# Kernel optimization log

Hardware: AMD Instinct MI355X
Metric: run time of the kernel (lower is better)

The kernel has to match this reference:

```python
import jax, jax.numpy as jnp
from jax import lax

D_MODEL = 1024
BATCH = 4
SEQ = 4096
DEPTH = 2

GRID_W = 64
CTX_LEN = 256

RWKV_HEADS = 8
RWKV_HEAD_DIM = 64
RWKV_WIDTH = RWKV_HEADS * RWKV_HEAD_DIM
DECAY_LORA = 64
AAA_LORA = 64
GATE_LORA = 128
N_DIR = 2
GN_EPS = 64e-5

MLA_HEADS = 8
QK_NOPE = 64
QK_ROPE = 32
QK_HEAD = QK_NOPE + QK_ROPE
V_HEAD = 64
MLA_WIDTH = MLA_HEADS * V_HEAD
Q_LORA = 384
KV_LORA = 128
ROPE_AXIS = QK_ROPE // 2
ROPE_THETA = 10000.0
Q_BLOCK = 128

FNO_GROUPS = 8
FNO_GROUP_DIM = 64
FNO_WIDTH = FNO_GROUPS * FNO_GROUP_DIM

N_BRANCH = 3
N_RWKV_IN = 3 * RWKV_WIDTH + N_DIR * DECAY_LORA + N_DIR * AAA_LORA + GATE_LORA
N_MLA_IN = Q_LORA + KV_LORA + QK_ROPE
N_IN = N_RWKV_IN + N_MLA_IN + FNO_WIDTH + N_BRANCH * D_MODEL
IN_SPLITS = (N_RWKV_IN, N_RWKV_IN + N_MLA_IN, N_RWKV_IN + N_MLA_IN + FNO_WIDTH)
RWKV_SPLITS = (RWKV_WIDTH, 2 * RWKV_WIDTH, 3 * RWKV_WIDTH,
               3 * RWKV_WIDTH + N_DIR * DECAY_LORA,
               3 * RWKV_WIDTH + N_DIR * DECAY_LORA + N_DIR * AAA_LORA)

FFN_HIDDEN = ((8 * D_MODEL + 3 * 256 - 1) // (3 * 256)) * 256
RMS_EPS = 1e-6


def rms_norm(x, g):
    xf = x.astype(jnp.float32)
    y = xf * lax.rsqrt(jnp.mean(xf * xf, axis=-1, keepdims=True) + RMS_EPS)
    return (y * g.astype(jnp.float32)).astype(x.dtype)


def modulate(h, shift, scale):
    return h * (1.0 + scale) + shift


def centred_shift_mix(z, mu_prev, mu_next):
    z_prev = jnp.pad(z, ((0, 0), (1, 0), (0, 0)))[:, :-1]
    z_next = jnp.pad(z, ((0, 0), (0, 1), (0, 0)))[:, 1:]
    return z + (z_prev - z) * mu_prev + (z_next - z) * mu_next


def rwkv_features(z, p):
    z = centred_shift_mix(z, p["mu_prev"], p["mu_next"])
    B, T, _ = z.shape
    r, k, v, zw, za, zg = jnp.split(z, RWKV_SPLITS, axis=-1)
    heads = lambda t: t.reshape(B, T, RWKV_HEADS, RWKV_HEAD_DIM)
    dir_heads = lambda t: t.reshape(B, T, N_DIR, RWKV_HEADS, RWKV_HEAD_DIM)
    zw = jnp.tanh(zw.reshape(B, T, N_DIR, DECAY_LORA))
    w_log = -jax.nn.softplus(-(p["w0"] + jnp.einsum("btdr,drc->btdc", zw, p["w2"]))) - 0.5
    decay = jnp.exp(-jnp.exp(w_log.astype(jnp.float32)))
    a = jax.nn.sigmoid(p["a0"] + jnp.einsum("btdr,drc->btdc", za.reshape(B, T, N_DIR, AAA_LORA), p["a2"]))
    g = jax.nn.sigmoid(zg) @ p["g2"]
    kk = heads(k * p["k_k"]).astype(jnp.float32)
    kk = kk / jnp.maximum(jnp.sqrt(jnp.sum(kk * kk, axis=-1, keepdims=True)), 1e-12)
    k_dir = k[:, :, None, :] * (1.0 + (a - 1.0) * p["k_a"])
    b_dir = kk[:, :, None] * dir_heads(a).astype(jnp.float32)
    return dict(r=heads(r), v=heads(v), kk=kk, g=g, decay=dir_heads(decay), k=dir_heads(k_dir), b=b_dir)


def rwkv_scan(state0, f, d, reverse):
    seq = (f["r"], f["decay"][:, :, d], f["k"][:, :, d], f["v"], f["kk"], f["b"][:, :, d])
    xs = tuple(jnp.moveaxis(t.astype(jnp.float32), 1, 0) for t in seq)

    def step(S, inp):
        r_t, w_t, k_t, v_t, kk_t, b_t = inp
        sa = -jnp.einsum("bhvk,bhk->bhv", S, kk_t)
        S = S * w_t[:, :, None, :] + sa[..., None] * b_t[:, :, None, :] + v_t[..., None] * k_t[:, :, None, :]
        return S, jnp.einsum("bhvk,bhk->bhv", S, r_t)

    S, ys = lax.scan(step, state0, xs, reverse=reverse)
    return S, jnp.moveaxis(ys, 0, 1)


def rwkv_output(y, f, p):
    B, T = y.shape[:2]
    mu = jnp.mean(y, axis=-1, keepdims=True)
    var = jnp.mean(jnp.square(y - mu), axis=-1, keepdims=True)
    yn = ((y - mu) * lax.rsqrt(var + GN_EPS)).reshape(B, T, RWKV_WIDTH) * p["gn_w"] + p["gn_b"]
    k_sum = f["k"].sum(axis=2)
    bonus = jnp.sum(f["r"] * p["r_k"] * k_sum, axis=-1, keepdims=True) * f["v"]
    o = (yn + bonus.reshape(B, T, RWKV_WIDTH)) * f["g"]
    return o.astype(f["g"].dtype) @ p["w_rwkv_o"]


def axial_rope_angles(n_tokens):
    rows = n_tokens // GRID_W
    row = jnp.broadcast_to(jnp.arange(rows)[:, None], (rows, GRID_W)).reshape(-1).astype(jnp.float32)
    col = jnp.broadcast_to(jnp.arange(GRID_W)[None, :], (rows, GRID_W)).reshape(-1).astype(jnp.float32)
    inv_freq = ROPE_THETA ** (-jnp.arange(0, ROPE_AXIS, 2, dtype=jnp.float32) / ROPE_AXIS)
    return row[:, None] * inv_freq, col[:, None] * inv_freq


def rotate_half(t, ang):
    t1, t2 = jnp.split(t, 2, axis=-1)
    cos = jnp.cos(ang)[:, None, :].astype(t.dtype)
    sin = jnp.sin(ang)[:, None, :].astype(t.dtype)
    return jnp.concatenate([t1 * cos - t2 * sin, t2 * cos + t1 * sin], axis=-1)


def apply_axial_rope(t, angles):
    ang_row, ang_col = angles
    t_nope, t_row, t_col = jnp.split(t, (QK_NOPE, QK_NOPE + ROPE_AXIS), axis=-1)
    return jnp.concatenate([t_nope, rotate_half(t_row, ang_row), rotate_half(t_col, ang_col)], axis=-1)


def mla_qkv(z, p, angles):
    B, T, _ = z.shape
    c_q, c_kv, k_rope = jnp.split(z, (Q_LORA, Q_LORA + KV_LORA), axis=-1)
    q = (rms_norm(c_q, p["g_cq"]) @ p["w_uq"]).reshape(B, T, MLA_HEADS, QK_HEAD)
    kv = (rms_norm(c_kv, p["g_ckv"]) @ p["w_ukv"]).reshape(B, T, MLA_HEADS, QK_NOPE + V_HEAD)
    k_nope, v = jnp.split(kv, (QK_NOPE,), axis=-1)
    k = jnp.concatenate([k_nope, jnp.broadcast_to(k_rope[:, :, None, :], (B, T, MLA_HEADS, QK_ROPE))], axis=-1)
    q = rms_norm(q, p["g_qn"])
    k = rms_norm(k, p["g_kn"])
    if angles is not None:
        q = apply_axial_rope(q, angles)
        k = apply_axial_rope(k, angles)
    return q, k, v


def block_attention(q, k, v):
    B, T, H, Dk = q.shape
    scale = Dk ** -0.5
    qb = q.reshape(B, T // Q_BLOCK, Q_BLOCK, H, Dk).transpose(1, 0, 2, 3, 4)

    def one_block(q_blk):
        s = jnp.einsum("bqhd,bkhd->bhqk", q_blk, k).astype(jnp.float32) * scale
        pr = jax.nn.softmax(s, axis=-1)
        return jnp.einsum("bhqk,bkhd->bqhd", pr.astype(v.dtype), v)

    o = lax.map(one_block, qb)
    return o.transpose(1, 0, 2, 3, 4).reshape(B, T, H * v.shape[-1])


def fourier_mix(z):
    B, T, _ = z.shape
    zg = z.astype(jnp.float32).reshape(B, T, FNO_GROUPS, FNO_GROUP_DIM)
    y = jnp.fft.fft2(zg, axes=(1, 3), norm="ortho").real
    return y.reshape(B, T, FNO_WIDTH).astype(z.dtype)


def merge_branches(z_gate, a_o, b_o, c_o, w_out):
    B, T, _ = z_gate.shape
    g = jax.nn.sigmoid(z_gate.reshape(B, T, N_BRANCH, D_MODEL))
    return (g[:, :, 0] * a_o + g[:, :, 1] * b_o + g[:, :, 2] * c_o) @ w_out


def swiglu(h, w_in, w_out):
    gate, up = jnp.split(h @ w_in, 2, axis=-1)
    return (jax.nn.silu(gate) * up) @ w_out


def setup_inputs(seed: int = 0) -> dict:
    key = jax.random.key(seed)
    ks = iter(jax.random.split(key, 64))
    L, D = DEPTH, D_MODEL
    f32 = jnp.float32
    nrm = lambda shape, s: jax.random.normal(next(ks), shape, f32) * s
    uni = lambda shape, lo, hi: jax.random.uniform(next(ks), shape, f32, lo, hi)
    return {
        "x": nrm((BATCH, SEQ, D), 1.0),
        "c": nrm((BATCH, D), 1.0),
        "ctx": nrm((BATCH, CTX_LEN, D), 1.0),
        "c_ctx": nrm((D,), 1.0),
        "w_mod": nrm((L, D, 6 * D), 0.02),
        "b_mod": nrm((L, 6 * D), 0.01),
        "g_norm1": 1.0 + nrm((L, D), 0.02),
        "w_in": nrm((L, D, N_IN), D ** -0.5),
        "mu_prev": uni((L, N_RWKV_IN), 0.0, 0.5),
        "mu_next": uni((L, N_RWKV_IN), 0.0, 0.5),
        "w0": uni((L, N_DIR, RWKV_WIDTH), -5.0, 1.0),
        "w2": nrm((L, N_DIR, DECAY_LORA, RWKV_WIDTH), 0.1 * DECAY_LORA ** -0.5),
        "a0": nrm((L, N_DIR, RWKV_WIDTH), 0.1),
        "a2": nrm((L, N_DIR, AAA_LORA, RWKV_WIDTH), 0.5 * AAA_LORA ** -0.5),
        "k_k": 0.85 + nrm((L, RWKV_WIDTH), 0.02),
        "k_a": 1.0 + nrm((L, RWKV_WIDTH), 0.02),
        "r_k": nrm((L, RWKV_HEADS, RWKV_HEAD_DIM), 0.1),
        "g2": nrm((L, GATE_LORA, RWKV_WIDTH), GATE_LORA ** -0.5),
        "gn_w": 1.0 + nrm((L, RWKV_WIDTH), 0.02),
        "gn_b": nrm((L, RWKV_WIDTH), 0.02),
        "w_rwkv_o": nrm((L, RWKV_WIDTH, D), RWKV_WIDTH ** -0.5),
        "g_cq": 1.0 + nrm((L, Q_LORA), 0.02),
        "g_ckv": 1.0 + nrm((L, KV_LORA), 0.02),
        "w_uq": nrm((L, Q_LORA, MLA_HEADS * QK_HEAD), Q_LORA ** -0.5),
        "w_ukv": nrm((L, KV_LORA, MLA_HEADS * (QK_NOPE + V_HEAD)), KV_LORA ** -0.5),
        "g_qn": 1.0 + nrm((L, QK_HEAD), 0.02),
        "g_kn": 1.0 + nrm((L, QK_HEAD), 0.02),
        "w_mla_o": nrm((L, MLA_WIDTH, D), MLA_WIDTH ** -0.5),
        "w_fno": nrm((L, FNO_WIDTH, D), FNO_WIDTH ** -0.5),
        "w_out": nrm((L, D, D), D ** -0.5),
        "g_norm2": 1.0 + nrm((L, D), 0.02),
        "w_ffn_in": nrm((L, D, 2 * FFN_HIDDEN), D ** -0.5),
        "w_ffn_out": nrm((L, FFN_HIDDEN, D), FFN_HIDDEN ** -0.5),
    }


def reference(x, c, ctx, c_ctx, w_mod, b_mod, g_norm1, w_in, mu_prev, mu_next, w0, w2, a0, a2,
              k_k, k_a, r_k, g2, gn_w, gn_b, w_rwkv_o, g_cq, g_ckv, w_uq, w_ukv, g_qn, g_kn,
              w_mla_o, w_fno, w_out, g_norm2, w_ffn_in, w_ffn_out):
    layer_params = dict(w_mod=w_mod, b_mod=b_mod, g_norm1=g_norm1, w_in=w_in, mu_prev=mu_prev,
                        mu_next=mu_next, w0=w0, w2=w2, a0=a0, a2=a2, k_k=k_k, k_a=k_a, r_k=r_k,
                        g2=g2, gn_w=gn_w, gn_b=gn_b, w_rwkv_o=w_rwkv_o, g_cq=g_cq, g_ckv=g_ckv,
                        w_uq=w_uq, w_ukv=w_ukv, g_qn=g_qn, g_kn=g_kn, w_mla_o=w_mla_o, w_fno=w_fno,
                        w_out=w_out, g_norm2=g_norm2, w_ffn_in=w_ffn_in, w_ffn_out=w_ffn_out)
    B, S, _ = x.shape
    angles = axial_rope_angles(S)
    zero_state = jnp.zeros((B, RWKV_HEADS, RWKV_HEAD_DIM, RWKV_HEAD_DIM), jnp.float32)
    cs = ctx
    for layer in range(DEPTH):
        p = {name: arr[layer] for name, arr in layer_params.items()}
        last = layer == DEPTH - 1
        mod_x = [m[:, None, :] for m in jnp.split(jax.nn.silu(c) @ p["w_mod"] + p["b_mod"], 6, axis=-1)]
        mod_c = jnp.split(jax.nn.silu(c_ctx) @ p["w_mod"] + p["b_mod"], 6, axis=-1)

        hc = modulate(rms_norm(cs, p["g_norm1"]), mod_c[0], mod_c[1])
        hx = modulate(rms_norm(x, p["g_norm1"]), mod_x[0], mod_x[1])
        zr_c, zm_c, zf_c, zg_c = jnp.split(hc @ p["w_in"], IN_SPLITS, axis=-1)
        zr_x, zm_x, zf_x, zg_x = jnp.split(hx @ p["w_in"], IN_SPLITS, axis=-1)

        fc = rwkv_features(zr_c, p)
# ... rest of the reference not shown
```

## Files before the change

kernel.hip:

```cpp
#include <hip/hip_runtime.h>
#include <hip/hip_cooperative_groups.h>
#include <stdint.h>
#include <stdio.h>
namespace cg = cooperative_groups;

#ifndef SINGLE
#define SINGLE 1
#endif

#ifndef ONLYP
#define ONLYP -1
#endif
#define PON(x) (ONLYP < 0 || ONLYP == (x))

typedef unsigned short bf16_t;
typedef __attribute__((ext_vector_type(8))) short bf16x8;
typedef __attribute__((ext_vector_type(16))) float f32x16;
typedef __attribute__((ext_vector_type(4))) unsigned int u32x4;

#define NX 16384
#define NCX 1024
#define NTOK 17408
#define NPH 29
#define LDS_BYTES 77824

static constexpr size_t UU = 17825792ull;
static constexpr size_t OFF_HBUF = 0;
static constexpr size_t OFF_RKV = 2 * UU;
static constexpr size_t OFF_KK = 5 * UU;
static constexpr size_t OFF_ZR = 6 * UU;
static constexpr size_t OFF_LORA = 12 * UU + UU / 4;
static constexpr size_t OFF_LD = 6 * UU;
static constexpr size_t OFF_A = 8 * UU;
static constexpr size_t OFF_G = 10 * UU;
static constexpr size_t OFF_YF = 11 * UU;
static constexpr size_t OFF_YB = 12 * UU;
static constexpr size_t OFF_RWO = 5 * UU;
static constexpr size_t OFF_ZF = 2 * UU;
static constexpr size_t OFF_ZM = 3 * UU;
static constexpr size_t OFF_Q = 6 * UU;
static constexpr size_t OFF_K = 7 * UU + UU / 2;
static constexpr size_t OFF_VT = 9 * UU;
static constexpr size_t OFF_FFT1 = 10 * UU;
static constexpr size_t OFF_ATT = 12 * UU;
static constexpr size_t OFF_Y = 3 * UU;
static constexpr size_t OFF_M = 6 * UU;
static constexpr size_t OFF_ACT = 2 * UU;
static constexpr size_t OFF_WFFN = 9 * UU;
static constexpr size_t OFF_WMIX = 13 * UU;
static constexpr size_t WE_IN = 0;
static constexpr size_t WE_W2 = WE_IN + 6048ull * 1024;
static constexpr size_t WE_A2 = WE_W2 + 65536;
static constexpr size_t WE_G2 = WE_A2 + 65536;
static constexpr size_t WE_RO = WE_G2 + 65536;
static constexpr size_t WE_MO = WE_RO + 524288;
static constexpr size_t WE_FO = WE_MO + 524288;
static constexpr size_t WE_UQ = WE_FO + 1048576;
static constexpr size_t WE_UKV = WE_UQ + 294912;
static constexpr size_t WE_OUT = WE_UKV + 131072;
static constexpr size_t WE_END = WE_OUT + 1048576;
static constexpr size_t WF_IN = 0;
static constexpr size_t WF_OUT = 5632ull * 1024;
static constexpr size_t OFF_SMALL = OFF_WMIX + WE_END * 2;
static constexpr size_t OFF_CS = OFF_SMALL;
static constexpr size_t OFF_MOD = OFF_CS + 4194304;
static constexpr size_t OFF_TW = OFF_MOD + 245760;
static constexpr size_t OFF_F1 = OFF_TW + 32768;
static constexpr size_t OFF_F2 = OFF_F1 + 16384;
static constexpr size_t OFF_F256 = OFF_F2 + 32768;
static constexpr size_t OFF_ROPE = OFF_F256 + 262144;
static constexpr size_t OFF_BAR = OFF_ROPE + 524288;
static constexpr size_t OFF_END = OFF_BAR + 16384;

struct Cx {
  char* ws;
  float* out;
  int tid;
};

struct Params {
  const float* in[33];
  float* out;
  char* ws;
};

__device__ __forceinline__ float bf2f(bf16_t v) { return __uint_as_float(((uint32_t)v) << 16); }
typedef __bf16 bf16v2_t __attribute__((ext_vector_type(2)));
typedef float f32v2_t __attribute__((ext_vector_type(2)));
__device__ __forceinline__ uint32_t pack2(float a, float b) {
  f32v2_t v; v[0] = a; v[1] = b;
  return __builtin_bit_cast(uint32_t, __builtin_convertvector(v, bf16v2_t));
}
__device__ __forceinline__ bf16_t f2bf(float f) { return (bf16_t)(pack2(f, 0.f) & 0xffffu); }
__device__ __forceinline__ float lo16(uint32_t u) { return __uint_as_float(u << 16); }
__device__ __forceinline__ float hi16(uint32_t u) { return __uint_as_float(u & 0xffff0000u); }
__device__ __forceinline__ float sigmoidf_(float v) { return 1.f / (1.f + __expf(-v)); }
__device__ __forceinline__ int mod_row(int row) { return row < NX ? (row >> 12) : 4; }

#define XB_TMO      128
#define XB_XCNT(j)  (256  + 64 * (j))
#define XB_XSUB(j)  (1280 + 64 * (j))
#define XB_XGEN(j)  (2304 + 64 * (j))
#define XB_TOP      3328
#define XB_TOPGEN   3392
#define XCD_BAR_WORDS 3456
#define XB_SPIN_CAP (1u << 18)
#define LAS __attribute__((address_space(3)))

__device__ __forceinline__ unsigned xb_ld(unsigned* p)              { return __hip_atomic_load(p, __ATOMIC_RELAXED, __HIP_MEMORY_SCOPE_AGENT); }
__device__ __forceinline__ unsigned xb_add(unsigned* p, unsigned v) { return __hip_atomic_fetch_add(p, v, __ATOMIC_RELAXED, __HIP_MEMORY_SCOPE_AGENT); }
__device__ __forceinline__ unsigned xb_xcc_id() { return (unsigned)__builtin_amdgcn_s_getreg((3 << 11) | 20) & 0xFu; }
#define XB_SPIN(cond, bar) do { unsigned _sp = 0; while (cond) { __builtin_amdgcn_s_sleep(1); \
    if ((++_sp & 255u) == 0u) { if (xb_ld(&(bar)[XB_TMO])) break; if (_sp > XB_SPIN_CAP) { atomicAdd(&(bar)[XB_TMO], 1u); break; } } } } while (0)

struct XcdBarrier {
    unsigned* bar; unsigned x;
    volatile LAS unsigned* st;
};

__device__ __forceinline__ XcdBarrier xcd_barrier_post(unsigned* bar, volatile LAS unsigned* st) {
    XcdBarrier b; b.bar = bar; b.x = xb_xcc_id(); b.st = st;
    if (threadIdx.x == 0) (void)xb_add(&bar[XB_XCNT(b.x)], 1u);
    return b;
}
__device__ __forceinline__ void xcd_barrier_complete(unsigned* bar, unsigned x, unsigned& nloc, unsigned& nx) {
// ... 12 lines not shown

__device__ __forceinline__ void xcd_barrier(const XcdBarrier& b) {
    asm volatile("s_waitcnt vmcnt(0)" ::: "memory");
    __syncthreads();
    if (threadIdx.x == 0) {
        unsigned* bar = b.bar;
        __builtin_amdgcn_s_waitcnt(0);
        unsigned nloc = b.st[0], nx = b.st[1];
        if (nloc == 0u) { xcd_barrier_complete(bar, b.x, nloc, nx); b.st[0] = nloc; b.st[1] = nx; }
        const unsigned old = xb_add(&bar[XB_XSUB(b.x)], 1u);
        const unsigned gen = old / nloc;
        if (old + 1u == (gen + 1u) * nloc) {
            __builtin_amdgcn_fence(__ATOMIC_RELEASE, "agent");
            asm volatile("s_waitcnt vmcnt(0)" ::: "memory");
            const unsigned og = xb_add(&bar[XB_TOP], 1u);
            const unsigned tg = og / nx;
            if (og + 1u == (tg + 1u) * nx) xb_add(&bar[XB_TOPGEN], 1u);
            else XB_SPIN(xb_ld(&bar[XB_TOPGEN]) == tg, bar);
            __builtin_amdgcn_fence(__ATOMIC_ACQUIRE, "agent");
            xb_add(&bar[XB_XGEN(b.x)], 1u);
            asm volatile("s_waitcnt vmcnt(0)" ::: "memory");
        } else {
            XB_SPIN(xb_ld(&bar[XB_XGEN(b.x)]) == gen, bar);
            __builtin_amdgcn_fence(__ATOMIC_ACQUIRE, "agent");
            asm volatile("s_waitcnt vmcnt(0)" ::: "memory");
        }
    }
    __syncthreads();
}


template <int BM, int BN, int WGM, int WGN, bool TRB>
struct Gemm {
  static constexpr int WM = BM / WGM, WN = BN / WGN, MT = WM / 32, NTL = WN / 32;
  static constexpr int CA = BM * 8 / 256, CB = BN * 8 / 256;
  static constexpr int SA_ELEMS = BM * 72, SB_ELEMS = BN * 72;

  __device__ static __forceinline__ void zero(f32x16 (&acc)[MT][NTL]) {
#pragma unroll
    for (int i = 0; i < MT; ++i)
#pragma unroll
      for (int j = 0; j < NTL; ++j)
#pragma unroll
        for (int r = 0; r < 16; ++r) acc[i][j][r] = 0.f;
  }

  __device__ static __forceinline__ void run(const Cx& X, const bf16_t* __restrict__ A, int lda, const bf16_t* __restrict__ B, int ldb,
                                             int K, char* smem, f32x16 (&acc)[MT][NTL]) {
    const int tid = X.tid, lane = tid & 63, w = tid >> 6;
    const int wm = w / WGN, wn = w % WGN;
    bf16_t* sA = (bf16_t*)smem;
    bf16_t* sB = sA + 2 * SA_ELEMS;
    uint4 ra0, ra1, ra2, ra3, rb0, rb1, rb2 = make_uint4(0, 0, 0, 0), rb3 = make_uint4(0, 0, 0, 0);
    static_assert(CA == 4 && CB >= 2 && CB <= 4, "tile loader shape");
    const int nk = K >> 6;
#define LDA_(i, k0) (*(const uint4*)(A + (size_t)((tid + 256 * (i)) >> 3) * lda + (k0) + ((tid + 256 * (i)) & 7) * 8))
#define LDB_(i, k0)                                                                                                        \
  (!TRB ? *(const uint4*)(B + (size_t)((tid + 256 * (i)) >> 3) * ldb + (k0) + ((tid + 256 * (i)) & 7) * 8)                 \
        : *(const uint4*)(B + (size_t)((k0) + (tid + 256 * (i)) / (BN / 8)) * ldb + ((tid + 256 * (i)) % (BN / 8)) * 8))
#define GLOAD(k0)                                                                      \
  {                                                                                    \
    ra0 = LDA_(0, k0); ra1 = LDA_(1, k0); ra2 = LDA_(2, k0); ra3 = LDA_(3, k0);        \
    rb0 = LDB_(0, k0); rb1 = LDB_(1, k0);                                              \
    if (CB > 2) rb2 = LDB_(2, k0);                                                     \
    if (CB > 3) rb3 = LDB_(3, k0);                                                     \
  }
#define STA_(i, buf, v) *(uint4*)(sA + (buf)*SA_ELEMS + ((tid + 256 * (i)) >> 3) * 72 + ((tid + 256 * (i)) & 7) * 8) = v
#define STB_(i, buf, v)                                                                                       \
  {                                                                                                           \
    const int c_ = tid + 256 * (i);                                                                           \
    if (!TRB) *(uint4*)(sB + (buf)*SB_ELEMS + (c_ >> 3) * 72 + (c_ & 7) * 8) = v;                             \
    else {                                                                                                    \
      bf16_t* p = sB + (buf)*SB_ELEMS + (c_ % (BN / 8)) * 8 * 72 + c_ / (BN / 8);                             \
      p[0] = (bf16_t)(v.x & 0xffff); p[72] = (bf16_t)(v.x >> 16);                                             \
      p[144] = (bf16_t)(v.y & 0xffff); p[216] = (bf16_t)(v.y >> 16);                                          \
      p[288] = (bf16_t)(v.z & 0xffff); p[360] = (bf16_t)(v.z >> 16);                                          \
      p[432] = (bf16_t)(v.w & 0xffff); p[504] = (bf16_t)(v.w >> 16);                                          \
    }                                                                                                         \
  }
#define SSTORE(buf)                                                                    \
  {                                                                                    \
    STA_(0, buf, ra0); STA_(1, buf, ra1); STA_(2, buf, ra2); STA_(3, buf, ra3);        \
    STB_(0, buf, rb0); STB_(1, buf, rb1);                                              \
    if (CB > 2) STB_(2, buf, rb2);                                                     \
    if (CB > 3) STB_(3, buf, rb3);                                                     \
  }
    GLOAD(0);
    SSTORE(0);
    __syncthreads();
    for (int kt = 0; kt < nk; ++kt) {
      const int buf = kt & 1;
      if (kt + 1 < nk) GLOAD((kt + 1) * 64);
      const bf16_t* pa = sA + buf * SA_ELEMS + (wm * WM + (lane & 31)) * 72 + (lane >> 5) * 8;
      const bf16_t* pb = sB + buf * SB_ELEMS + (wn * WN + (lane & 31)) * 72 + (lane >> 5) * 8;
#pragma unroll
      for (int ks = 0; ks < 4; ++ks) {
        bf16x8 af[MT], bfr[NTL];
#pragma unroll
        for (int i = 0; i < MT; ++i) af[i] = *(const bf16x8*)(pa + i * 32 * 72 + ks * 16);
#pragma unroll
        for (int j = 0; j < NTL; ++j) bfr[j] = *(const bf16x8*)(pb + j * 32 * 72 + ks * 16);
#pragma unroll
        for (int i = 0; i < MT; ++i)
#pragma unroll
          for (int j = 0; j < NTL; ++j) acc[i][j] = __builtin_amdgcn_mfma_f32_32x32x16_bf16(af[i], bfr[j], acc[i][j], 0, 0, 0);
      }
      if (kt + 1 < nk) SSTORE(buf ^ 1);
      __syncthreads();
    }
#undef GLOAD
#undef SSTORE
#undef LDA_
#undef LDB_
#undef STA_
#undef STB_
  }
};

typedef Gemm<128, 128, 2, 2, false> G22;
typedef Gemm<128, 128, 2, 2, true> G22T;
typedef Gemm<128, 64, 2, 2, false> GMG;
typedef Gemm<128, 96, 4, 1, false> GQ;
typedef Gemm<128, 128, 4, 1, false> GKV;

#define ROW_OF(reg) (((reg) & 3) + 8 * ((reg) >> 2) + 4 * (lane >> 5))

__device__ __forceinline__ void job_mod(const Params& P, const Cx& X, char* smem, int job) {
  float* sc = (float*)smem;
  const int tid = X.tid;
  for (int i = tid; i < 5 * 1024; i += 256) {
    int r = i >> 10, k = i & 1023;
    float v = r < 4 ? P.in[1][r * 1024 + k] : P.in[3][k];
    sc[i] = v / (1.f + expf(-v));
  }
  __syncthreads();
  const int l = job / 96, n = (job % 96) * 64 + (tid & 63), w = tid >> 6;
  const float* W = P.in[4] + (size_t)l * 1024 * 6144;
  float a0 = 0, a1 = 0, a2 = 0, a3 = 0, a4 = 0;
#pragma unroll 4
  for (int k = w * 256; k < w * 256 + 256; ++k) {
    float wv = W[(size_t)k * 6144 + n];
    a0 += sc[k] * wv; a1 += sc[1024 + k] * wv; a2 += sc[2048 + k] * wv; a3 += sc[3072 + k] * wv; a4 += sc[4096 + k] * wv;
  }
  float* red = sc + 5 * 1024;
  red[(w * 5 + 0) * 64 + (tid & 63)] = a0; red[(w * 5 + 1) * 64 + (tid & 63)] = a1; red[(w * 5 + 2) * 64 + (tid & 63)] = a2;
  red[(w * 5 + 3) * 64 + (tid & 63)] = a3; red[(w * 5 + 4) * 64 + (tid & 63)] = a4;
  __syncthreads();
  float* modv = (float*)(X.ws + OFF_MOD);
  for (int i = tid; i < 320; i += 256) {
    int r = i >> 6, c = i & 63;
    int nn = (job % 96) * 64 + c;
    float s = red[(0 * 5 + r) * 64 + c] + red[(1 * 5 + r) * 64 + c] + red[(2 * 5 + r) * 64 + c] + red[(3 * 5 + r) * 64 + c];
    modv[(size_t)(l * 5 + r) * 6144 + nn] = s + P.in[5][l * 6144 + nn];
  }
  __syncthreads();
}

__device__ __forceinline__ void job_tables(const Params& P, const Cx& X, int job) {
  float2* tw = (float2*)(X.ws + OFF_TW);
  bf16_t* F1 = (bf16_t*)(X.ws + OFF_F1);
  bf16_t* F2 = (bf16_t*)(X.ws + OFF_F2);
  bf16_t* F256 = (bf16_t*)(X.ws + OFF_F256);
// ... 266 lines not shown
}

__device__ __forceinline__ void r1b_tile(const Params& P, const Cx& X, int layer, int t, char* smem) {
  const int lane = X.tid & 63, w = X.tid >> 6;
  const int mt = t % 136, rest = t / 136;
  const int nt = rest & 3, type = rest >> 2;
  const int m0 = mt * 128, n0 = nt * 128;
  const bf16_t* lora = (const bf16_t*)(X.ws + OFF_LORA) + (size_t)m0 * 384;
  const bf16_t* W = (const bf16_t*)(X.ws + OFF_WMIX);
  f32x16 acc[2][2];
  G22::zero(acc);
  if (type < 2) G22::run(X, lora + type * 64, 384, W + WE_W2 + type * 32768 + (size_t)n0 * 64, 64, 64, smem, acc);
  else if (type < 4) G22::run(X, lora + 128 + (type - 2) * 64, 384, W + WE_A2 + (type - 2) * 32768 + (size_t)n0 * 64, 64, 64, smem, acc);
  else G22::run(X, lora + 256, 384, W + WE_G2 + (size_t)n0 * 128, 128, 128, smem, acc);
  const int row0 = m0 + (w >> 1) * 64, col0 = n0 + (w & 1) * 64;
  bf16_t* ld = (bf16_t*)(X.ws + OFF_LD);
  bf16_t* ab = (bf16_t*)(X.ws + OFF_A);
  bf16_t* gb = (bf16_t*)(X.ws + OFF_G);
#pragma unroll
  for (int j = 0; j < 2; ++j) {
    const int col = col0 + j * 32 + (lane & 31);
    float bias = 0.f;
    if (type < 2) bias = P.in[10][(layer * 2 + type) * 512 + col];
    else if (type < 4) bias = P.in[12][(layer * 2 + type - 2) * 512 + col];
#pragma unroll
    for (int i = 0; i < 2; ++i)
#pragma unroll
      for (int r = 0; r < 16; ++r) {
        int row = row0 + i * 32 + ROW_OF(r);
        float v = acc[i][j][r] + bias;
        if (type < 2) ld[(size_t)row * 1024 + type * 512 + col] = f2bf(-0.60653066f / (1.f + __expf(-v)));
        else if (type < 4) ab[(size_t)row * 1024 + (type - 2) * 512 + col] = f2bf(1.f / (1.f + __expf(-v)));
        else gb[(size_t)row * 512 + col] = f2bf(v);
      }
  }
}

template <int CTRL>
__device__ __forceinline__ float dpp_f(float x) {
  return __int_as_float(__builtin_amdgcn_update_dpp(0, __float_as_int(x), CTRL, 0xf, 0xf, false));
}
__device__ __forceinline__ float red16(float x) {
  x += dpp_f<0x128>(x);
  x += dpp_f<0x124>(x);
  x += dpp_f<0x4E>(x);
  x += dpp_f<0xB1>(x);
  return x;
}
__device__ __forceinline__ int scan_tokrow(int b, int dir, int i) {
  if (i < 256) return NX + b * 256 + (dir ? 255 - i : i);
  int t = i - 256;
  return b * 4096 + (dir ? 4095 - t : t);
}
__device__ __forceinline__ void scan_job(const Params& P, const Cx& X, int layer, int bj, char* smem) {
  const int tid = X.tid, lane = tid & 63, w = tid >> 6;
  const int s = bj >> 2, rq = bj & 3;
  const int dir = s >> 5, b = (s & 31) >> 3, h = s & 7;
  float* sv = (float*)smem;
  float* sy = sv + 2 * 16 * 6 * 64;
  const bf16_t* rkv = (const bf16_t*)(X.ws + OFF_RKV);
  const bf16_t* kkb = (const bf16_t*)(X.ws + OFF_KK);
  const bf16_t* ab = (const bf16_t*)(X.ws + OFF_A);
  const bf16_t* ldb = (const bf16_t*)(X.ws + OFF_LD);
  bf16_t* yout = (bf16_t*)(X.ws + (dir ? OFF_YB : OFF_YF));
  const int lst = tid >> 4, lch = (tid & 15) * 4;
  const float4 ka4 = *(const float4*)(P.in[15] + layer * 512 + h * 64 + lch);
  uint2 pr, pk, pv, pkk, pa, pl;
#define SLOAD(chunk)                                                          \
  {                                                                           \
    int row = scan_tokrow(b, dir, (chunk)*16 + lst);                          \
    const bf16_t* p0 = rkv + (size_t)row * 1536 + h * 64 + lch;               \
    pr = *(const uint2*)p0; pk = *(const uint2*)(p0 + 512); pv = *(const uint2*)(p0 + 1024); \
    pkk = *(const uint2*)(kkb + (size_t)row * 512 + h * 64 + lch);            \
    pa = *(const uint2*)(ab + (size_t)row * 1024 + dir * 512 + h * 64 + lch); \
    pl = *(const uint2*)(ldb + (size_t)row * 1024 + dir * 512 + h * 64 + lch);\
  }
#define SSTORE2(buf)                                                          \
  {                                                                           \
    float* d = sv + ((buf)*16 + lst) * 384 + lch;                             \
    float a0 = lo16(pa.x), a1 = hi16(pa.x), a2 = lo16(pa.y), a3 = hi16(pa.y); \
    float k0 = lo16(pk.x), k1 = hi16(pk.x), k2 = lo16(pk.y), k3 = hi16(pk.y); \
    float q0 = lo16(pkk.x), q1 = hi16(pkk.x), q2 = lo16(pkk.y), q3 = hi16(pkk.y); \
    *(float4*)(d) = make_float4(q0, q1, q2, q3);                              \
    *(float4*)(d + 64) = make_float4(__expf(lo16(pl.x)), __expf(hi16(pl.x)), __expf(lo16(pl.y)), __expf(hi16(pl.y))); \
    *(float4*)(d + 128) = make_float4(q0 * a0, q1 * a1, q2 * a2, q3 * a3);    \
    *(float4*)(d + 192) = make_float4(k0 * (1.f + (a0 - 1.f) * ka4.x), k1 * (1.f + (a1 - 1.f) * ka4.y), k2 * (1.f + (a2 - 1.f) * ka4.z), k3 * (1.f + (a3 - 1.f) * ka4.w)); \
    *(float4*)(d + 256) = make_float4(lo16(pr.x), hi16(pr.x), lo16(pr.y), hi16(pr.y)); \
    *(float4*)(d + 320) = make_float4(lo16(pv.x), hi16(pv.x), lo16(pv.y), hi16(pv.y)); \
  }
  SLOAD(0);
  SSTORE2(0);
  __syncthreads();
  const int rl = w * 4 + (lane >> 4), ci = (lane & 15) * 4;
  const int vrow = rq * 16 + rl;
  float S0 = 0.f, S1 = 0.f, S2 = 0.f, S3 = 0.f;
  for (int chunk = 0; chunk < 272; ++chunk) {
    const int buf = chunk & 1;
    if (chunk + 1 < 272) SLOAD(chunk + 1);
    const float* base = sv + buf * 16 * 384;
#pragma unroll 4
    for (int st = 0; st < 16; ++st) {
      const float* d = base + st * 384;
      float4 kk4 = *(const float4*)(d + ci);
      float4 w4 = *(const float4*)(d + 64 + ci);
      float4 b4 = *(const float4*)(d + 128 + ci);
      float4 kd4 = *(const float4*)(d + 192 + ci);
      float4 r4 = *(const float4*)(d + 256 + ci);
      float vv = d[320 + vrow];
      float sa = S0 * kk4.x + S1 * kk4.y + S2 * kk4.z + S3 * kk4.w;
      sa = -red16(sa);
      S0 = S0 * w4.x + vv * kd4.x; S1 = S1 * w4.y + vv * kd4.y; S2 = S2 * w4.z + vv * kd4.z; S3 = S3 * w4.w + vv * kd4.w;
      S0 += sa * b4.x; S1 += sa * b4.y; S2 += sa * b4.z; S3 += sa * b4.w;
      float y = S0 * r4.x + S1 * r4.y + S2 * r4.z + S3 * r4.w;
      y = red16(y);
      if ((lane & 15) == 0) sy[(buf * 16 + st) * 16 + rl] = y;
    }
    if (chunk + 1 < 272) SSTORE2(buf ^ 1);
    __syncthreads();
    {
      int st = tid >> 4, r = tid & 15;
      int row = scan_tokrow(b, dir, chunk * 16 + st);
      yout[(size_t)row * 512 + h * 64 + rq * 16 + r] = f2bf(sy[(buf * 16 + st) * 16 + r]);
    }
  }
#undef SLOAD
#undef SSTORE2
  __syncthreads();
}

__device__ __forceinline__ void s2_job(const Params& P, const Cx& X, int layer, int job) {
  const int tid = X.tid;
  const int row = job * 4 + (tid >> 6);
  const int c0 = (tid & 63) * 8;
  const bf16_t* rkv = (const bf16_t*)(X.ws + OFF_RKV) + (size_t)row * 1536;
  uint4 ur = *(const uint4*)(rkv + c0), uk = *(const uint4*)(rkv + 512 + c0), uv = *(const uint4*)(rkv + 1024 + c0);
  uint4 ua0 = *(const uint4*)((const bf16_t*)(X.ws + OFF_A) + (size_t)row * 1024 + c0);
  uint4 ua1 = *(const uint4*)((const bf16_t*)(X.ws + OFF_A) + (size_t)row * 1024 + 512 + c0);
  uint4 ug = *(const uint4*)((const bf16_t*)(X.ws + OFF_G) + (size_t)row * 512 + c0);
  uint4 uyf = *(const uint4*)((const bf16_t*)(X.ws + OFF_YF) + (size_t)row * 512 + c0);
  uint4 uyb = *(const uint4*)((const bf16_t*)(X.ws + OFF_YB) + (size_t)row * 512 + c0);
  const uint32_t r4[4] = {ur.x, ur.y, ur.z, ur.w}, k4[4] = {uk.x, uk.y, uk.z, uk.w}, v4[4] = {uv.x, uv.y, uv.z, uv.w};
  const uint32_t a04[4] = {ua0.x, ua0.y, ua0.z, ua0.w}, a14[4] = {ua1.x, ua1.y, ua1.z, ua1.w}, g4[4] = {ug.x, ug.y, ug.z, ug.w};
  const uint32_t yf4[4] = {uyf.x, uyf.y, uyf.z, uyf.w}, yb4[4] = {uyb.x, uyb.y, uyb.z, uyb.w};
  float y[8], vv[8], gg[8];
  float sum = 0.f, bon = 0.f;
  const float* rk = P.in[16] + layer * 512 + c0;
  const float* ka = P.in[15] + layer * 512 + c0;
#pragma unroll
  for (int i = 0; i < 4; ++i) {
#pragma unroll
    for (int hh = 0; hh < 2; ++hh) {
      int e = 2 * i + hh;
      float r = hh ? hi16(r4[i]) : lo16(r4[i]);
      float k = hh ? hi16(k4[i]) : lo16(k4[i]);
      float a0 = hh ? hi16(a04[i]) : lo16(a04[i]);
      float a1 = hh ? hi16(a14[i]) : lo16(a14[i]);
      y[e] = (hh ? hi16(yf4[i]) : lo16(yf4[i])) + (hh ? hi16(yb4[i]) : lo16(yb4[i]));
      vv[e] = hh ? hi16(v4[i]) : lo16(v4[i]);
      gg[e] = hh ? hi16(g4[i]) : lo16(g4[i]);
      sum += y[e];
      float ksum = k * (2.f + (a0 + a1 - 2.f) * ka[e]);
      bon += r * rk[e] * ksum;
    }
  }
  sum += __shfl_xor(sum, 1); sum += __shfl_xor(sum, 2); sum += __shfl_xor(sum, 4);
  bon += __shfl_xor(bon, 1); bon += __shfl_xor(bon, 2); bon += __shfl_xor(bon, 4);
  const float mu = sum * (1.f / 64.f);
  float var = 0.f;
// ... 376 lines not shown
  const int hid = ((n0 + (w & 1) * 64) >> 6) * 32 + (lane & 31);
#pragma unroll
  for (int i = 0; i < 2; ++i)
#pragma unroll
    for (int r = 0; r < 16; ++r) {
      float g = acc[i][0][r], u = acc[i][1][r];
      act[(size_t)(row0 + i * 32 + ROW_OF(r)) * 2816 + hid] = f2bf(g / (1.f + __expf(-g)) * u);
    }
}
__device__ __forceinline__ void f2_tile(const Params& P, const Cx& X, int layer, int t, int mtiles, char* smem) {
  const int lane = X.tid & 63, w = X.tid >> 6;
  const int mt = t % mtiles, nt = t / mtiles;
  const int m0 = mt * 128, n0 = nt * 128;
  f32x16 acc[2][2];
  G22::zero(acc);
  G22::run(X, (const bf16_t*)(X.ws + OFF_ACT) + (size_t)m0 * 2816, 2816, (const bf16_t*)(X.ws + OFF_WFFN) + WF_OUT + (size_t)n0 * 2816, 2816, 2816, smem, acc);
  const int row0 = m0 + (w >> 1) * 64, col0 = n0 + (w & 1) * 64;
  const float* modv = (const float*)(X.ws + OFF_MOD) + (size_t)(layer * 5 + mod_row(m0)) * 6144 + 5120;
  float* dst = (m0 < NX) ? X.out : (float*)(X.ws + OFF_CS) - (size_t)NX * 1024;
#pragma unroll
  for (int j = 0; j < 2; ++j) {
    const int col = col0 + j * 32 + (lane & 31);
    const float mg = modv[col];
#pragma unroll
    for (int i = 0; i < 2; ++i)
#pragma unroll
      for (int r = 0; r < 16; ++r) {
        size_t idx = (size_t)(row0 + i * 32 + ROW_OF(r)) * 1024 + col;
        dst[idx] = dst[idx] + mg * acc[i][j][r];
      }
  }
}

__device__ __forceinline__ Cx fresh(const Cx& X) {
  int t = X.tid;
  asm volatile("" : "+v"(t));
  return Cx{X.ws, X.out, t};
}
__device__ __forceinline__ void run_p(const Params& P, const Cx& X, int layer, int p, char* smem) {
  const int G = gridDim.x, B = blockIdx.x;
  if (p < 0) {
    if (!PON(14)) return;
    for (int j = B; j < 192 + 55; j += G) { if (j < 192) job_mod(P, fresh(X), smem, j); else job_tables(P, fresh(X), j - 192); }
    return;
  }
  const int mtiles = layer == 0 ? 136 : 128;
  switch (p) {
    case 0: if (!PON(0)) break;
      for (int j = B; j < NCW1 + 4352; j += G) { if (j < NCW1) cw_mixer_job(P, fresh(X), layer, j, smem); else norm_job(P, fresh(X), layer, 0, j - NCW1); }
      break;
    case 1: if (!PON(1)) break; for (int j = B; j < 136 * 15; j += G) g1a_tile(P, fresh(X), j, smem); break;
    case 2: if (!PON(2)) break; for (int j = B; j < NTOK; j += G) r1a_row(P, fresh(X), layer, j); break;
    case 3: if (!PON(3)) break; for (int j = B; j < 136 * 20; j += G) r1b_tile(P, fresh(X), layer, j, smem); break;
    case 4: if (!PON(4)) break; for (int j = B; j < 256; j += G) scan_job(P, fresh(X), layer, j, smem); break;
    case 5: if (!PON(5)) break; for (int j = B; j < 4352; j += G) s2_job(P, fresh(X), layer, j); break;
    case 6: if (!PON(6)) break; for (int j = B; j < 136 * 9; j += G) g1b_tile(P, fresh(X), j, smem); break;
    case 7: if (!PON(7)) break;
      for (int j = B; j < 2176 + 1024; j += G) {
        if (j < 1088) q1_kv_tile(P, fresh(X), layer, j, smem);
        else if (j < 2176) { if (layer == 0 || (j - 1088) % 136 < 128) q1_q_tile(P, fresh(X), layer, j - 1088, smem); }
        else fft1_tile(P, fresh(X), j - 2176, smem);
      }
      break;
    case 8: if (!PON(8)) break; {
      const int nctx = layer == 0 ? 64 : 0;
      for (int j = B; j < 1024 + 1024 + 2 * nctx; j += G) {
        const bool isc = (j >= 2048 && j < 2048 + nctx);
        if (j < 1024 || isc) attn_item(P, fresh(X), isc ? j - 2048 : j, isc, smem);
        else if (j < 2048) fft2_tile(P, fresh(X), j - 1024, smem);
        else ctxdft_tile(P, fresh(X), j - 2048 - nctx, smem);
      }
    } break;
    case 9: if (!PON(9)) break; for (int j = B; j < mtiles * 16; j += G) mg_tile(P, fresh(X), j, mtiles, smem); break;
    case 10: if (!PON(10)) break;
      for (int j = B; j < mtiles * 8 + NCW2; j += G) { if (j < mtiles * 8) wo_tile(P, fresh(X), layer, j, mtiles, smem); else cw_ffn_job(P, fresh(X), layer, j - mtiles * 8, smem); }
      break;
    case 11: if (!PON(11)) break; for (int j = B; j < mtiles * 32; j += G) norm_job(P, fresh(X), layer, 1, j); break;
    case 12: if (!PON(12)) break; for (int j = B; j < mtiles * 44; j += G) f1_tile(P, fresh(X), j, mtiles, smem); break;
    case 13: if (!PON(13)) break; for (int j = B; j < mtiles * 8; j += G) f2_tile(P, fresh(X), layer, j, mtiles, smem); break;
  }
}

#if SINGLE
__global__ void __launch_bounds__(256, 2) fwd_kernel(Params P, int ph_lo, int ph_hi, int use_sync) {
  extern __shared__ __attribute__((aligned(16))) char smem[];
  volatile LAS unsigned* xst = (volatile LAS unsigned*)(smem + LDS_BYTES - 16);
  if (threadIdx.x == 0) { xst[0] = 0u; xst[1] = 0u; }
  __syncthreads();
  XcdBarrier xb = xcd_barrier_post((unsigned*)(P.ws + OFF_BAR), xst);
#pragma unroll 1
  for (int ph = ph_lo; ph < ph_hi; ++ph) {
    char* ws = P.ws; float* out = P.out; int tid = threadIdx.x;
    asm volatile("" : "+s"(ws));
    asm volatile("" : "+s"(out));
    asm volatile("" : "+v"(tid));
    const Cx X{ws, out, tid};
    if (ph == 0) run_p(P, X, 0, -1, smem);
    else run_p(P, X, (ph - 1) / 14, (ph - 1) % 14, smem);
    if (use_sync && ph + 1 < ph_hi) { if (ph == ph_lo) cg::this_grid().sync(); else xcd_barrier(xb); }
  }
}

#else
template <int PP>
__global__ void __launch_bounds__(256) phase_kernel(Params P, int layer) {
  extern __shared__ __attribute__((aligned(16))) char smem[];
  const Cx X{P.ws, P.out, (int)threadIdx.x};
  run_p(P, X, layer, PP, smem);
}
#endif

extern "C" void kernel_launch(void* const* d_in, const int* in_sizes, int n_in, void* d_out, int out_size, void* d_ws,
                              size_t ws_size, hipStream_t stream) {
  static int grid = 0;
  if (grid == 0) {
    if (n_in != 33 || ws_size < OFF_END) { fprintf(stderr, "kernel_launch: unexpected n_in %d / ws_size %zu (need %zu)\n", n_in, ws_size, (size_t)OFF_END); grid = -1; return; }
    int dev = 0, cus = 0, per_cu = 0;
    hipGetDevice(&dev);
    hipDeviceGetAttribute(&cus, hipDeviceAttributeMultiprocessorCount, dev);
#if SINGLE
    hipFuncSetAttribute((const void*)fwd_kernel, hipFuncAttributeMaxDynamicSharedMemorySize, LDS_BYTES);
    hipOccupancyMaxActiveBlocksPerMultiprocessor(&per_cu, (const void*)fwd_kernel, 256, LDS_BYTES);
#else
#define SA(pp) hipFuncSetAttribute((const void*)phase_kernel<pp>, hipFuncAttributeMaxDynamicSharedMemorySize, LDS_BYTES)
    SA(-1); SA(0); SA(1); SA(2); SA(3); SA(4); SA(5); SA(6); SA(7); SA(8); SA(9); SA(10); SA(11); SA(12); SA(13);
    per_cu = 2;
#endif
    if (per_cu < 1) { fprintf(stderr, "kernel_launch: occupancy query returned %d\n", per_cu); grid = -1; return; }
    if (per_cu > 2) per_cu = 2;
    grid = cus * per_cu;
  }
  if (grid < 0) return;
  if (hipMemsetAsync((char*)d_ws + OFF_BAR, 0, 16384, stream) != hipSuccess) { fprintf(stderr, "kernel_launch: memset failed\n"); return; }
  Params P{};
  for (int i = 0; i < 33; ++i) P.in[i] = (const float*)d_in[i];
  P.out = (float*)d_out;
  P.ws = (char*)d_ws;
#if SINGLE
  int lo = 0, hi = NPH, us = 1;
  void* args[] = {&P, &lo, &hi, &us};
  hipError_t e = hipLaunchCooperativeKernel((const void*)fwd_kernel, dim3(grid), dim3(256), args, LDS_BYTES, stream);
  if (e != hipSuccess) fprintf(stderr, "cooperative launch failed: %s (grid %d)\n", hipGetErrorString(e), grid);
#else
#define LP(pp, ly) hipLaunchKernelGGL(phase_kernel<pp>, dim3(grid), dim3(256), LDS_BYTES, stream, P, ly)
  LP(-1, 0);
  for (int ly = 0; ly < 2; ++ly) {
    LP(0, ly); LP(1, ly); LP(2, ly); LP(3, ly); LP(4, ly); LP(5, ly); LP(6, ly); LP(7, ly); LP(8, ly); LP(9, ly); LP(10, ly); LP(11, ly); LP(12, ly); LP(13, ly);
  }
#endif
}
```

Measured before the change: 5.779 ms.

## Deepen GEMM prefetch, vectorize RWKV scan inner loop, and restrict scan to one block per CU

The GEMM tile loop now holds two register sets of prefetched tiles, so global loads run two k-steps ahead instead of one. The RWKV scan inner step uses packed float2 FMAs with software-pipelined LDS loads and collects y values in registers before a single store. A hardware-ID slot counter elects one workgroup per CU to pull scan jobs from an atomic queue, which avoids two scan blocks sharing a CU. A compile-time probe macro can also repeat a chosen phase for timing. The extra registers risk lowering occupancy, and the dynamic queue adds atomic traffic.

```diff
diff --git a/kernel.hip b/kernel.hip
--- a/kernel.hip
+++ b/kernel.hip
@@ -22,6 +22,10 @@
 #define NCX 1024
 #define NTOK 17408
 #define NPH 29
+#ifndef PROBE_P
+#define PROBE_P -1
+#endif
+#define PROBE_N 2
 #define LDS_BYTES 77824
 
 static constexpr size_t UU = 17825792ull;
@@ -70,7 +74,8 @@
 static constexpr size_t OFF_F256 = OFF_F2 + 32768;
 static constexpr size_t OFF_ROPE = OFF_F256 + 262144;
 static constexpr size_t OFF_BAR = OFF_ROPE + 524288;
-static constexpr size_t OFF_END = OFF_BAR + 16384;
+static constexpr size_t OFF_TICK = OFF_BAR + 16384;
+static constexpr size_t OFF_END = OFF_TICK + 16384;
 
 struct Cx {
   char* ws;
@@ -189,18 +194,19 @@
     bf16_t* sA = (bf16_t*)smem;
     bf16_t* sB = sA + 2 * SA_ELEMS;
     uint4 ra0, ra1, ra2, ra3, rb0, rb1, rb2 = make_uint4(0, 0, 0, 0), rb3 = make_uint4(0, 0, 0, 0);
+    uint4 qa0, qa1, qa2, qa3, qb0, qb1, qb2 = make_uint4(0, 0, 0, 0), qb3 = make_uint4(0, 0, 0, 0);
     static_assert(CA == 4 && CB >= 2 && CB <= 4, "tile loader shape");
     const int nk = K >> 6;
 #define LDA_(i, k0) (*(const uint4*)(A + (size_t)((tid + 256 * (i)) >> 3) * lda + (k0) + ((tid + 256 * (i)) & 7) * 8))
 #define LDB_(i, k0)                                                                                                        \
   (!TRB ? *(const uint4*)(B + (size_t)((tid + 256 * (i)) >> 3) * ldb + (k0) + ((tid + 256 * (i)) & 7) * 8)                 \
         : *(const uint4*)(B + (size_t)((k0) + (tid + 256 * (i)) / (BN / 8)) * ldb + ((tid + 256 * (i)) % (BN / 8)) * 8))
-#define GLOAD(k0)                                                                      \
-  {                                                                                    \
-    ra0 = LDA_(0, k0); ra1 = LDA_(1, k0); ra2 = LDA_(2, k0); ra3 = LDA_(3, k0);        \
-    rb0 = LDB_(0, k0); rb1 = LDB_(1, k0);                                              \
-    if (CB > 2) rb2 = LDB_(2, k0);                                                     \
-    if (CB > 3) rb3 = LDB_(3, k0);                                                     \
+#define GLOAD(R, k0)                                                                           \
+  {                                                                                            \
+    R##a0 = LDA_(0, k0); R##a1 = LDA_(1, k0); R##a2 = LDA_(2, k0); R##a3 = LDA_(3, k0);        \
+    R##b0 = LDB_(0, k0); R##b1 = LDB_(1, k0);                                                  \
+    if (CB > 2) R##b2 = LDB_(2, k0);                                                           \
+    if (CB > 3) R##b3 = LDB_(3, k0);                                                           \
   }
 #define STA_(i, buf, v) *(uint4*)(sA + (buf)*SA_ELEMS + ((tid + 256 * (i)) >> 3) * 72 + ((tid + 256 * (i)) & 7) * 8) = v
 #define STB_(i, buf, v)                                                                                       \
@@ -215,36 +221,42 @@
       p[432] = (bf16_t)(v.w & 0xffff); p[504] = (bf16_t)(v.w >> 16);                                          \
     }                                                                                                         \
   }
-#define SSTORE(buf)                                                                    \
-  {                                                                                    \
-    STA_(0, buf, ra0); STA_(1, buf, ra1); STA_(2, buf, ra2); STA_(3, buf, ra3);        \
-    STB_(0, buf, rb0); STB_(1, buf, rb1);                                              \
-    if (CB > 2) STB_(2, buf, rb2);                                                     \
-    if (CB > 3) STB_(3, buf, rb3);                                                     \
-  }
-    GLOAD(0);
-    SSTORE(0);
+#define SSTORE(R, buf)                                                                         \
+  {                                                                                            \
+    STA_(0, buf, R##a0); STA_(1, buf, R##a1); STA_(2, buf, R##a2); STA_(3, buf, R##a3);        \
+    STB_(0, buf, R##b0); STB_(1, buf, R##b1);                                                  \
+    if (CB > 2) STB_(2, buf, R##b2);                                                           \
+    if (CB > 3) STB_(3, buf, R##b3);                                                           \
+  }
+#define COMPUTE(buf)                                                                                               \
+  {                                                                                                                \
+    const bf16_t* pa = sA + (buf)*SA_ELEMS + (wm * WM + (lane & 31)) * 72 + (lane >> 5) * 8;                       \
+    const bf16_t* pb = sB + (buf)*SB_ELEMS + (wn * WN + (lane & 31)) * 72 + (lane >> 5) * 8;                       \
+    _Pragma("unroll") for (int ks = 0; ks < 4; ++ks) {                                                             \
+      bf16x8 af[MT], bfr[NTL];                                                                                     \
+      _Pragma("unroll") for (int i = 0; i < MT; ++i) af[i] = *(const bf16x8*)(pa + i * 32 * 72 + ks * 16);         \
+      _Pragma("unroll") for (int j = 0; j < NTL; ++j) bfr[j] = *(const bf16x8*)(pb + j * 32 * 72 + ks * 16);       \
+      _Pragma("unroll") for (int i = 0; i < MT; ++i)                                                               \
+        _Pragma("unroll") for (int j = 0; j < NTL; ++j)                                                            \
+          acc[i][j] = __builtin_amdgcn_mfma_f32_32x32x16_bf16(af[i], bfr[j], acc[i][j], 0, 0, 0);                  \
+    }                                                                                                              \
+  }
+    GLOAD(r, 0);
+    if (nk > 1) GLOAD(q, 64);
+    SSTORE(r, 0);
     __syncthreads();
-    for (int kt = 0; kt < nk; ++kt) {
-      const int buf = kt & 1;
-      if (kt + 1 < nk) GLOAD((kt + 1) * 64);
-      const bf16_t* pa = sA + buf * SA_ELEMS + (wm * WM + (lane & 31)) * 72 + (lane >> 5) * 8;
-      const bf16_t* pb = sB + buf * SB_ELEMS + (wn * WN + (lane & 31)) * 72 + (lane >> 5) * 8;
-#pragma unroll
-      for (int ks = 0; ks < 4; ++ks) {
-        bf16x8 af[MT], bfr[NTL];
-#pragma unroll
-        for (int i = 0; i < MT; ++i) af[i] = *(const bf16x8*)(pa + i * 32 * 72 + ks * 16);
-#pragma unroll
-        for (int j = 0; j < NTL; ++j) bfr[j] = *(const bf16x8*)(pb + j * 32 * 72 + ks * 16);
-#pragma unroll
-        for (int i = 0; i < MT; ++i)
-#pragma unroll
-          for (int j = 0; j < NTL; ++j) acc[i][j] = __builtin_amdgcn_mfma_f32_32x32x16_bf16(af[i], bfr[j], acc[i][j], 0, 0, 0);
-      }
-      if (kt + 1 < nk) SSTORE(buf ^ 1);
+    for (int kt = 0; kt < nk; kt += 2) {
+      if (kt + 2 < nk) GLOAD(r, (kt + 2) * 64);
+      COMPUTE(0);
+      if (kt + 1 < nk) SSTORE(q, 1);
       __syncthreads();
-    }
+      if (kt + 1 >= nk) break;
+      if (kt + 3 < nk) GLOAD(q, (kt + 3) * 64);
+      COMPUTE(1);
+      if (kt + 2 < nk) SSTORE(r, 0);
+      __syncthreads();
+    }
+#undef COMPUTE
 #undef GLOAD
 #undef SSTORE
 #undef LDA_
@@ -617,6 +629,7 @@
   int t = i - 256;
   return b * 4096 + (dir ? 4095 - t : t);
 }
+typedef float f2_t __attribute__((ext_vector_type(2)));
 __device__ __forceinline__ void scan_job(const Params& P, const Cx& X, int layer, int bj, char* smem) {
   const int tid = X.tid, lane = tid & 63, w = tid >> 6;
   const int s = bj >> 2, rq = bj & 3;
@@ -656,29 +669,54 @@
   SLOAD(0);
   SSTORE2(0);
   __syncthreads();
-  const int rl = w * 4 + (lane >> 4), ci = (lane & 15) * 4;
-  const int vrow = rq * 16 + rl;
-  float S0 = 0.f, S1 = 0.f, S2 = 0.f, S3 = 0.f;
+  const int rp = lane >> 4, ci = (lane & 15) * 4;
+  const int vrow = rq * 16 + w * 4 + rp;
+  f2_t A01 = {0.f, 0.f}, A23 = {0.f, 0.f};
   for (int chunk = 0; chunk < 272; ++chunk) {
     const int buf = chunk & 1;
     if (chunk + 1 < 272) SLOAD(chunk + 1);
-    const float* base = sv + buf * 16 * 384;
-#pragma unroll 4
-    for (int st = 0; st < 16; ++st) {
-      const float* d = base + st * 384;
-      float4 kk4 = *(const float4*)(d + ci);
-      float4 w4 = *(const float4*)(d + 64 + ci);
-      float4 b4 = *(const float4*)(d + 128 + ci);
-      float4 kd4 = *(const float4*)(d + 192 + ci);
-      float4 r4 = *(const float4*)(d + 256 + ci);
-      float vv = d[320 + vrow];
-      float sa = S0 * kk4.x + S1 * kk4.y + S2 * kk4.z + S3 * kk4.w;
-      sa = -red16(sa);
-      S0 = S0 * w4.x + vv * kd4.x; S1 = S1 * w4.y + vv * kd4.y; S2 = S2 * w4.z + vv * kd4.z; S3 = S3 * w4.w + vv * kd4.w;
-      S0 += sa * b4.x; S1 += sa * b4.y; S2 += sa * b4.z; S3 += sa * b4.w;
-      float y = S0 * r4.x + S1 * r4.y + S2 * r4.z + S3 * r4.w;
-      y = red16(y);
-      if ((lane & 15) == 0) sy[(buf * 16 + st) * 16 + rl] = y;
+    {
+      const float* base = sv + buf * 16 * 384;
+      float ysel = 0.f;
+      float4 p0kk, p0w, p0b, p0kd, p0r, p1kk, p1w, p1b, p1kd, p1r;
+      float p0v, p1v;
+#define LDS_SET(S, st)                                     \
+  {                                                        \
+    const float* d = base + (st)*384;                      \
+    S##kk = *(const float4*)(d + ci);                      \
+    S##w = *(const float4*)(d + 64 + ci);                  \
+    S##b = *(const float4*)(d + 128 + ci);                 \
+    S##kd = *(const float4*)(d + 192 + ci);                \
+    S##r = *(const float4*)(d + 256 + ci);                 \
+    S##v = d[320 + vrow];                                  \
+  }
+#define STEP(S, st)                                                                                   \
+  {                                                                                                   \
+    const f2_t kk01 = {S##kk.x, S##kk.y}, kk23 = {S##kk.z, S##kk.w}, w01 = {S##w.x, S##w.y}, w23 = {S##w.z, S##w.w}; \
+    const f2_t b01 = {S##b.x, S##b.y}, b23 = {S##b.z, S##b.w}, kd01 = {S##kd.x, S##kd.y}, kd23 = {S##kd.z, S##kd.w}; \
+    const f2_t r01 = {S##r.x, S##r.y}, r23 = {S##r.z, S##r.w};                                        \
+    f2_t ta = __builtin_elementwise_fma(A01, kk01, A23 * kk23);                                       \
+    const float sa = -red16(ta[0] + ta[1]);                                                           \
+    const f2_t va = {S##v, S##v}, sa2 = {sa, sa};                                                     \
+    A01 = __builtin_elementwise_fma(A01, w01, va * kd01); A23 = __builtin_elementwise_fma(A23, w23, va * kd23); \
+    A01 = __builtin_elementwise_fma(sa2, b01, A01); A23 = __builtin_elementwise_fma(sa2, b23, A23);   \
+    f2_t ya = __builtin_elementwise_fma(A01, r01, A23 * r23);                                         \
+    const float y0 = red16(ya[0] + ya[1]);                                                            \
+    ysel = ((lane & 15) == (st)) ? y0 : ysel;                                                         \
+  }
+      LDS_SET(p0, 0);
+#pragma unroll
+      for (int st = 0; st < 16; st += 2) {
+        LDS_SET(p1, st + 1);
+        __builtin_amdgcn_sched_barrier(0);
+        STEP(p0, st);
+        if (st + 2 < 16) LDS_SET(p0, st + 2);
+        __builtin_amdgcn_sched_barrier(0);
+        STEP(p1, st + 1);
+      }
+#undef LDS_SET
+#undef STEP
+      sy[(buf * 16 + (lane & 15)) * 16 + w * 4 + rp] = ysel;
     }
     if (chunk + 1 < 272) SSTORE2(buf ^ 1);
     __syncthreads();
@@ -1161,7 +1199,20 @@
     case 1: if (!PON(1)) break; for (int j = B; j < 136 * 15; j += G) g1a_tile(P, fresh(X), j, smem); break;
     case 2: if (!PON(2)) break; for (int j = B; j < NTOK; j += G) r1a_row(P, fresh(X), layer, j); break;
     case 3: if (!PON(3)) break; for (int j = B; j < 136 * 20; j += G) r1b_tile(P, fresh(X), layer, j, smem); break;
-    case 4: if (!PON(4)) break; for (int j = B; j < 256; j += G) scan_job(P, fresh(X), layer, j, smem); break;
+    case 4: if (!PON(4)) break; {
+      volatile int* sflag = (volatile int*)(smem + LDS_BYTES - 32);
+      if (sflag[0]) {
+        unsigned* ctr = (unsigned*)(X.ws + OFF_TICK) + 2048 + layer * 64;
+        for (;;) {
+          __syncthreads();
+          if (X.tid == 0) sflag[1] = (int)atomicAdd(ctr, 1u);
+          __syncthreads();
+          const int j = sflag[1];
+          if (j >= 256) break;
+          scan_job(P, fresh(X), layer, j, smem);
+        }
+      }
+    } break;
     case 5: if (!PON(5)) break; for (int j = B; j < 4352; j += G) s2_job(P, fresh(X), layer, j); break;
     case 6: if (!PON(6)) break; for (int j = B; j < 136 * 9; j += G) g1b_tile(P, fresh(X), j, smem); break;
     case 7: if (!PON(7)) break;
@@ -1197,6 +1248,13 @@
   if (threadIdx.x == 0) { xst[0] = 0u; xst[1] = 0u; }
   __syncthreads();
   XcdBarrier xb = xcd_barrier_post((unsigned*)(P.ws + OFF_BAR), xst);
+  if (threadIdx.x == 0) {
+    const unsigned hwid = (unsigned)__builtin_amdgcn_s_getreg((31 << 11) | 4);
+    const unsigned slot = ((xb_xcc_id() * 8u + ((hwid >> 13) & 7u)) * 2u + ((hwid >> 12) & 1u)) * 16u + ((hwid >> 8) & 15u);
+    const unsigned t = atomicAdd((unsigned*)(P.ws + OFF_TICK) + slot, 1u);
+    *(volatile int*)(smem + LDS_BYTES - 32) = (t == 0u) ? 1 : 0;
+  }
+  __syncthreads();
 #pragma unroll 1
   for (int ph = ph_lo; ph < ph_hi; ++ph) {
     char* ws = P.ws; float* out = P.out; int tid = threadIdx.x;
@@ -1205,7 +1263,13 @@
     asm volatile("" : "+v"(tid));
     const Cx X{ws, out, tid};
     if (ph == 0) run_p(P, X, 0, -1, smem);
-    else run_p(P, X, (ph - 1) / 14, (ph - 1) % 14, smem);
+    else {
+      run_p(P, X, (ph - 1) / 14, (ph - 1) % 14, smem);
+      if (PROBE_P >= 0 && (ph - 1) % 14 == PROBE_P) {
+#pragma unroll 1
+        for (int rep = 0; rep < PROBE_N; ++rep) { xcd_barrier(xb); run_p(P, X, (ph - 1) / 14, PROBE_P, smem); }
+      }
+    }
     if (use_sync && ph + 1 < ph_hi) { if (ph == ph_lo) cg::this_grid().sync(); else xcd_barrier(xb); }
   }
 }
@@ -1240,7 +1304,7 @@
     grid = cus * per_cu;
   }
   if (grid < 0) return;
-  if (hipMemsetAsync((char*)d_ws + OFF_BAR, 0, 16384, stream) != hipSuccess) { fprintf(stderr, "kernel_launch: memset failed\n"); return; }
+  if (hipMemsetAsync((char*)d_ws + OFF_BAR, 0, 32768, stream) != hipSuccess) { fprintf(stderr, "kernel_launch: memset failed\n"); return; }
   Params P{};
   for (int i = 0; i < 33; ++i) P.in[i] = (const float*)d_in[i];
   P.out = (float*)d_out;
```

Result: faster. 5.148 ms (-10.9%).
